# Kernel tuning notes

Hardware: AMD Instinct MI355X
Metric: run time of the kernel (lower is better)

## Reference

```python
import math
import jax
import jax.numpy as jnp
from jax import lax

D_MODEL = 1024
BATCH = 16
SEQ = 4096
DEPTH = 1
DEC_BATCH = 16
DEC_SEQ = 2048

N_META = 16
D_FF = 2816
EPS = 1e-6
H_A = 8
DH_A = 64
DV_A = 2 * DH_A
Q_BLOCK = 128
N_BUCKETS = 32
MAX_DISTANCE = 128
H_R = 16
N_R = 64
C_R = H_R * N_R
R_W = 64
R_A = 64
R_G = 128
LNX_EPS = 64e-5
ATT_QK = H_A * 2 * DH_A
ATT_V = H_A * DV_A
ATT_COLS = 2 * ATT_QK + ATT_V
RW_SIZES = (C_R, C_R, C_R, R_W, R_W, R_A, R_A, R_G)
RW_COLS = sum(RW_SIZES)
GATE_COLS = 2 * D_MODEL
N_IN = ATT_COLS + RW_COLS + GATE_COLS


def _split(x, sizes):
    cuts, acc = [], 0
    for s in sizes[:-1]:
        acc += s
        cuts.append(acc)
    return jnp.split(x, cuts, axis=-1)


def _rmsnorm(x, g):
    xf = x.astype(jnp.float32)
    y = xf * lax.rsqrt(jnp.mean(xf * xf, axis=-1, keepdims=True) + EPS)
    return (y * g.astype(jnp.float32)).astype(x.dtype)


def _swiglu(x, w_gate, w_up, w_down):
    return (jax.nn.silu(x @ w_gate) * (x @ w_up)) @ w_down


def _rel_bucket(rel):
    nb = N_BUCKETS // 2
    max_exact = nb // 2
    n = jnp.abs(rel)
    nf = jnp.maximum(n, 1).astype(jnp.float32)
    large = max_exact + (jnp.log(nf / max_exact) / math.log(MAX_DISTANCE / max_exact) * (nb - max_exact)).astype(jnp.int32)
    large = jnp.minimum(large, nb - 1)
    return (rel > 0).astype(jnp.int32) * nb + jnp.where(n < max_exact, n, large)


def _diff_attention(q, k, v, lam, rel_bias):
    B, L = q.shape[0], q.shape[1]
    n_blk = -(-L // Q_BLOCK)
    Lp = n_blk * Q_BLOCK
    qb = jnp.pad(q, ((0, 0), (0, Lp - L), (0, 0), (0, 0), (0, 0)))
    qb = jnp.moveaxis(qb.reshape(B, n_blk, Q_BLOCK, H_A, 2, DH_A), 1, 0)
    k1, k2 = k[..., 0, :], k[..., 1, :]
    k_pos = jnp.arange(L, dtype=jnp.int32)
    scale = DH_A ** -0.5
    table = rel_bias.astype(jnp.float32)

    def block(args):
        q_blk, start = args
        q_pos = start + jnp.arange(Q_BLOCK, dtype=jnp.int32)
        bias = jnp.transpose(table[_rel_bucket(k_pos[None, :] - q_pos[:, None])], (2, 0, 1))
        s1 = jnp.einsum('bqhd,bkhd->bhqk', q_blk[..., 0, :], k1) * scale + bias
        s2 = jnp.einsum('bqhd,bkhd->bhqk', q_blk[..., 1, :], k2) * scale + bias
        p = jax.nn.softmax(s1, axis=-1) - lam * jax.nn.softmax(s2, axis=-1)
        return jnp.einsum('bhqk,bkhd->bqhd', p, v)

    starts = jnp.arange(n_blk, dtype=jnp.int32) * Q_BLOCK
    out = lax.map(block, (qb, starts))
    return jnp.moveaxis(out, 0, 1).reshape(B, Lp, H_A, DV_A)[:, :L]


def _diff_attn_branch(p, l, P):
    B, L = p.shape[0], p.shape[1]
    q, k, v = _split(p.astype(jnp.float32), (ATT_QK, ATT_QK, ATT_V))
    q = q.reshape(B, L, H_A, 2, DH_A)
    k = k.reshape(B, L, H_A, 2, DH_A)
    v = v.reshape(B, L, H_A, DV_A)
    lam_init = 0.8 - 0.6 * math.exp(-0.3 * l)
    lam = (jnp.exp(jnp.sum(P['attn_lambda_q1'][l].astype(jnp.float32) * P['attn_lambda_k1'][l]))
           - jnp.exp(jnp.sum(P['attn_lambda_q2'][l].astype(jnp.float32) * P['attn_lambda_k2'][l])) + lam_init)
    o = _diff_attention(q, k, v, lam, P['rel_bias'])
    o = _rmsnorm(o, P['attn_subln'][l]) * (1.0 - lam_init)
    return o.reshape(B, L, ATT_V) @ P['w_attn_branch'][l]


def _centred_shift_mix(p, mu_prev, mu_next):
    prev = jnp.pad(p, ((0, 0), (1, 0), (0, 0)))[:, :-1]
    nxt = jnp.pad(p, ((0, 0), (0, 1), (0, 0)))[:, 1:]
    return p + mu_prev * (prev - p) + mu_next * (nxt - p)


def _wkv7_scan(r, w, k, v, a, b, reverse):
    def step(S, inp):
        r_t, w_t, k_t, v_t, a_t, b_t = inp
        sa = jnp.einsum('bhvk,bhk->bhv', S, a_t)
        S = S * w_t[:, :, None, :] + sa[..., None] * b_t[:, :, None, :] + v_t[..., None] * k_t[:, :, None, :]
        return S, jnp.einsum('bhvk,bhk->bhv', S, r_t)

    xs = tuple(jnp.moveaxis(t, 1, 0) for t in (r, w, k, v, a, b))
    S0 = jnp.zeros((r.shape[0], H_R, N_R, N_R), jnp.float32)
    _, ys = lax.scan(step, S0, xs, reverse=reverse)
    return jnp.moveaxis(ys, 0, 1)


def _rwkv7_direction(rh, vh, k, kk, wd, ad, w0, w2, a0, a2, k_a, r_k, reverse):
    B, L = k.shape[0], k.shape[1]
    logw = -jax.nn.softplus(-(w0 + jnp.tanh(wd) @ w2)) - 0.5
    decay = jnp.exp(-jnp.exp(logw)).reshape(B, L, H_R, N_R)
    a = jax.nn.sigmoid(a0 + ad @ a2)
    kd = (k * (1.0 + (a - 1.0) * k_a)).reshape(B, L, H_R, N_R)
    ah = a.reshape(B, L, H_R, N_R)
    y = _wkv7_scan(rh, decay, kd, vh, -kk, kk * ah, reverse)
    bonus = jnp.sum(rh * kd * r_k, axis=-1, keepdims=True) * vh
    return y, bonus


def _rwkv7_branch(p, l, P):
    B, L = p.shape[0], p.shape[1]
    p = _centred_shift_mix(p.astype(jnp.float32), P['rw_mu_prev'][l], P['rw_mu_next'][l])
    r, k, v, wd_f, wd_b, ad_f, ad_b, gd = _split(p, RW_SIZES)
    g = jax.nn.sigmoid(gd) @ P['rw_g2'][l]
    kk = (k * P['rw_k_k'][l]).reshape(B, L, H_R, N_R)
    kk = kk / jnp.maximum(jnp.sqrt(jnp.sum(kk * kk, axis=-1, keepdims=True)), 1e-12)
    rh = r.reshape(B, L, H_R, N_R)
    vh = v.reshape(B, L, H_R, N_R)
    y_f, bonus_f = _rwkv7_direction(rh, vh, k, kk, wd_f, ad_f, P['rw_w0'][l, 0], P['rw_w2'][l, 0],
                                    P['rw_a0'][l, 0], P['rw_a2'][l, 0], P['rw_k_a'][l], P['rw_r_k'][l], False)
    y_b, bonus_b = _rwkv7_direction(rh, vh, k, kk, wd_b, ad_b, P['rw_w0'][l, 1], P['rw_w2'][l, 1],
                                    P['rw_a0'][l, 1], P['rw_a2'][l, 1], P['rw_k_a'][l], P['rw_r_k'][l], True)
    y = y_f + y_b
    mu = jnp.mean(y, axis=-1, keepdims=True)
    var = jnp.mean(jnp.square(y - mu), axis=-1, keepdims=True)
    y = ((y - mu) * lax.rsqrt(var + LNX_EPS)).reshape(B, L, C_R) * P['rw_lnx_w'][l] + P['rw_lnx_b'][l]
    y = y + (bonus_f + bonus_b).reshape(B, L, C_R)
    return (y * g) @ P['w_rw_branch'][l]


def _layer(x, l, P):
    dt = x.dtype
    h = x + (0.5 * _swiglu(_rmsnorm(x, P['ffn1_norm'][l]), P['ffn1_w_gate'][l], P['ffn1_w_up'][l], P['ffn1_w_down'][l])).astype(dt)
    u = _rmsnorm(h, P['mix_norm'][l])
    p_att, p_rw, p_gate = _split(u @ P['w_in'][l], (ATT_COLS, RW_COLS, GATE_COLS))
    y_att = _diff_attn_branch(p_att, l, P)
    y_rw = _rwkv7_branch(p_rw, l, P)
    g_att, g_rw = jnp.split(jax.nn.sigmoid(p_gate.astype(jnp.float32)), 2, axis=-1)
    merged = g_att * y_att + g_rw * y_rw
    h = h + (merged @ P['w_out'][l]).astype(dt)
    h = h + (0.5 * _swiglu(_rmsnorm(h, P['ffn2_norm'][l]), P['ffn2_w_gate'][l], P['ffn2_w_up'][l], P['ffn2_w_down'][l])).astype(dt)
    return h


def _encode(x, P):
    B = x.shape[0]
    meta = jnp.broadcast_to(P['meta_tokens'].astype(x.dtype)[None], (B, N_META, D_MODEL))
    h = jnp.concatenate([meta, x], axis=1)
    for l in range(DEPTH):
        h = _layer(h, l, P)
    return _rmsnorm(h, P['final_norm'])[:, N_META:]


def setup_inputs(seed: int = 0) -> dict:
    key = jax.random.key(seed)
    ks = iter(jax.random.split(key, 48))
    f32 = jnp.float32

    def nrm(shape, scale):
        return jax.random.normal(next(ks), shape, f32) * scale

    def gain(shape):
        return 1.0 + nrm(shape, 0.02)

    def unif(shape, lo, hi):
        return jax.random.uniform(next(ks), shape, f32, lo, hi)

    return {
        'x_prompt': nrm((BATCH, SEQ, D_MODEL), 1.0),
        'x_sample': nrm((DEC_BATCH, DEC_SEQ, D_MODEL), 1.0),
        'meta_tokens': nrm((N_META, D_MODEL), 1.0),
        'rel_bias': nrm((N_BUCKETS, H_A), 0.5),
        'ffn1_norm': gain((DEPTH, D_MODEL)),
        'ffn1_w_gate': nrm((DEPTH, D_MODEL, D_FF), D_MODEL ** -0.5),
        'ffn1_w_up': nrm((DEPTH, D_MODEL, D_FF), D_MODEL ** -0.5),
        'ffn1_w_down': nrm((DEPTH, D_FF, D_MODEL), D_FF ** -0.5),
        'mix_norm': gain((DEPTH, D_MODEL)),
        'w_in': nrm((DEPTH, D_MODEL, N_IN), D_MODEL ** -0.5),
        'attn_lambda_q1': nrm((DEPTH, DH_A), 0.1),
        'attn_lambda_k1': nrm((DEPTH, DH_A), 0.1),
        'attn_lambda_q2': nrm((DEPTH, DH_A), 0.1),
        'attn_lambda_k2': nrm((DEPTH, DH_A), 0.1),
        'attn_subln': gain((DEPTH, DV_A)),
        'w_attn_branch': nrm((DEPTH, ATT_V, D_MODEL), ATT_V ** -0.5),
        'rw_mu_prev': unif((DEPTH, RW_COLS), 0.0, 0.5),
        'rw_mu_next': unif((DEPTH, RW_COLS), 0.0, 0.5),
        'rw_w0': unif((DEPTH, 2, C_R), -6.0, -1.0),
        'rw_w2': nrm((DEPTH, 2, R_W, C_R), 0.5 * R_W ** -0.5),
        'rw_a0': nrm((DEPTH, 2, C_R), 0.5),
        'rw_a2': nrm((DEPTH, 2, R_A, C_R), 0.5 * R_A ** -0.5),
        'rw_g2': nrm((DEPTH, R_G, C_R), R_G ** -0.5),
        'rw_k_k': 0.85 + nrm((DEPTH, C_R), 0.02),
        'rw_k_a': gain((DEPTH, C_R)),
        'rw_r_k': nrm((DEPTH, H_R, N_R), 0.1),
        'rw_lnx_w': gain((DEPTH, C_R)),
        'rw_lnx_b': nrm((DEPTH, C_R), 0.02),
        'w_rw_branch': nrm((DEPTH, C_R, D_MODEL), C_R ** -0.5),
# ... rest of the reference not shown
```

## Files before the change

### kernel.hip

```cpp
#include <hip/hip_runtime.h>
#include <hip/hip_cooperative_groups.h>
#include <stdint.h>
#include <string.h>
#include <stdio.h>
namespace cg = cooperative_groups;

typedef unsigned short u16;
typedef short bf16x8 __attribute__((ext_vector_type(8)));
typedef float f32x16 __attribute__((ext_vector_type(16)));
typedef float f32x4 __attribute__((ext_vector_type(4)));
typedef float f32x2 __attribute__((ext_vector_type(2)));
typedef unsigned u32x4 __attribute__((ext_vector_type(4)));
typedef unsigned u32x2 __attribute__((ext_vector_type(2)));
typedef __bf16 bf16x2_t __attribute__((ext_vector_type(2)));
typedef _Float16 f16x2_t __attribute__((ext_vector_type(2)));

#define NIN 8576
#define FFD 2816
#define EPSN 1e-6f
#define LOG2E 1.4426950408889634f
#define NGROUPS 6
#define PH_PER_G 13
#define NPHASES (1 + NGROUPS * PH_PER_G)
#define MAXROWS 16512

struct Params {
  const float *x_prompt, *x_sample, *meta, *rel_bias, *ffn1_norm, *ffn1_wg, *ffn1_wu, *ffn1_wd, *mix_norm, *w_in;
  const float *lq1, *lk1, *lq2, *lk2, *subln, *w_attn, *mu_prev, *mu_next, *rw_w0, *rw_w2, *rw_a0, *rw_a2, *rw_g2;
  const float *k_k, *k_a, *r_k, *lnx_w, *lnx_b, *w_rw, *w_out, *ffn2_norm, *ffn2_wg, *ffn2_wu, *ffn2_wd, *final_norm;
  float* out;
  u16 *W1A, *WD1, *WIN, *WATT, *WRW, *WOUT, *W2A, *WD2, *W2F, *W2B, *A2F, *A2B, *G2T;
  float* lut; int* cnt; float* lam; unsigned* bar;
  float* H; u16 *HB, *ACT, *P, *RKV, *DIR0, *DIR1, *G, *O, *MERGED, *Y0, *Y1, *F;
  float *ss0, *ss1, *ss2, *ss3;
};

typedef const Params __attribute__((address_space(4))) CP;
struct Grp { int nseq, L, S, M; const float* x; float* out; };

__device__ __forceinline__ Grp get_grp(CP& p, int g) {
  Grp r;
  if (g < 4) { r.nseq = 4; r.L = 4112; r.S = 4096; r.x = p.x_prompt + (size_t)g * 4 * 4096 * 1024; r.out = p.out + (size_t)g * 4 * 4096 * 1024; }
  else { r.nseq = 8; r.L = 2064; r.S = 2048; r.x = p.x_sample + (size_t)(g - 4) * 8 * 2048 * 1024; r.out = p.out + (size_t)16 * 4096 * 1024 + (size_t)(g - 4) * 8 * 2048 * 1024; }
  r.M = r.nseq * r.L;
  return r;
}

__device__ __forceinline__ int ltid() { int t = threadIdx.x; asm volatile("" : "+v"(t)); return t; }
__device__ __forceinline__ unsigned pk_bf16(float a, float b) {
  f32x2 v = {a, b};
  bf16x2_t r = __builtin_convertvector(v, bf16x2_t);
  return __builtin_bit_cast(unsigned, r);
}
__device__ __forceinline__ float bf_lo(unsigned u) { return __uint_as_float(u << 16); }
__device__ __forceinline__ float bf_hi(unsigned u) { return __uint_as_float(u & 0xffff0000u); }
__device__ __forceinline__ unsigned pk_f16(float a, float b) {
  f32x2 v = {a, b};
  f16x2_t r = __builtin_convertvector(v, f16x2_t);
  return __builtin_bit_cast(unsigned, r);
}
__device__ __forceinline__ float h_lo(unsigned u) { f16x2_t r = __builtin_bit_cast(f16x2_t, u); return (float)r.x; }
__device__ __forceinline__ float h_hi(unsigned u) { f16x2_t r = __builtin_bit_cast(f16x2_t, u); return (float)r.y; }
__device__ __forceinline__ u16 bf16_1(float a) { return (u16)(pk_bf16(a, 0.f) & 0xffffu); }
__device__ __forceinline__ float sigm(float x) { return 1.f / (1.f + __expf(-x)); }
__device__ __forceinline__ float wave_sum(float v) {
#pragma unroll
  for (int o = 32; o > 0; o >>= 1) v += __shfl_xor(v, o);
  return v;
}
template <int CTRL> __device__ __forceinline__ float dppf(float x) {
  return __int_as_float(__builtin_amdgcn_update_dpp(0, __float_as_int(x), CTRL, 0xf, 0xf, true));
}
__device__ __forceinline__ float reduce8(float x) {
  x += dppf<0xB1>(x);
  x += dppf<0x4E>(x);
  x += dppf<0x141>(x);
  return x;
}
__device__ __forceinline__ float reduce4(float x) {
  x += dppf<0xB1>(x);
  x += dppf<0x4E>(x);
  return x;
}

__device__ void prep_transpose(const float* __restrict__ src, int K, int N, u16* __restrict__ dst,
// ... 307 lines not shown

__device__ __forceinline__ void epi_adir(const f32x16 (&acc)[2][2], int nbase, int tbase, int M, CP& p, int dir) {
  const int lane = ltid() & 63, l32 = lane & 31, h = lane >> 5;
  const int head = nbase >> 6;
  u16* DIR = dir ? p.DIR1 : p.DIR0;
  const float* a0 = p.rw_a0 + dir * 1024;
#pragma unroll
  for (int tb = 0; tb < 2; ++tb) {
    const int tok = tbase + tb * 32 + l32;
    const bool valid = tok < M;
    const int tk = valid ? tok : M - 1;
    const size_t rec = ((size_t)tk * 16 + head) * 192;
    float nsq = 0.f;
#pragma unroll
    for (int nb = 0; nb < 2; ++nb)
#pragma unroll
      for (int i = 0; i < 4; ++i) {
        const int c = nb * 32 + 8 * i + 4 * h;
        const u32x2 kr = *(const u32x2*)(DIR + rec + 64 + c);
        const f32x4 kkw = *(const f32x4*)(p.k_k + nbase + c);
        const float q0 = h_lo(kr.x) * kkw[0], q1 = h_hi(kr.x) * kkw[1], q2 = h_lo(kr.y) * kkw[2], q3 = h_hi(kr.y) * kkw[3];
        nsq += q0 * q0 + q1 * q1 + q2 * q2 + q3 * q3;
      }
    nsq += __shfl_xor(nsq, 32);
    const float inv = 1.f / fmaxf(sqrtf(nsq), 1e-12f);
    if (valid) {
#pragma unroll
      for (int nb = 0; nb < 2; ++nb)
#pragma unroll
        for (int i = 0; i < 4; ++i) {
          const int c = nb * 32 + 8 * i + 4 * h;
          const u32x2 kr = *(const u32x2*)(DIR + rec + 64 + c);
          const float kv[4] = {h_lo(kr.x), h_hi(kr.x), h_lo(kr.y), h_hi(kr.y)};
          const f32x4 kkw = *(const f32x4*)(p.k_k + nbase + c);
          const f32x4 kaw = *(const f32x4*)(p.k_a + nbase + c);
          const f32x4 a0v = *(const f32x4*)(a0 + nbase + c);
          float kk[4], kd[4], bp[4];
#pragma unroll
          for (int j = 0; j < 4; ++j) {
            const float k = kv[j];
            kk[j] = k * kkw[j] * inv;
            const float aa = sigm(a0v[j] + acc[nb][tb][4 * i + j]);
            kd[j] = k * (1.f + (aa - 1.f) * kaw[j]);
            bp[j] = -kk[j] * aa;
          }
          if (dir == 0) *(u32x2*)(p.RKV + rec + 64 + c) = (u32x2){pk_f16(kk[0], kk[1]), pk_f16(kk[2], kk[3])};
          *(u32x2*)(DIR + rec + 64 + c) = (u32x2){pk_f16(kd[0], kd[1]), pk_f16(kd[2], kd[3])};
          *(u32x2*)(DIR + rec + 128 + c) = (u32x2){pk_f16(bp[0], bp[1]), pk_f16(bp[2], bp[3])};
        }
    }
  }
}

__device__ void scan_task(CP& p, const Grp& G, int task, char* lds) {
  const int half = task & 1, dir = (task >> 1) & 1, head = (task >> 2) & 15, s = task >> 6;
  float* buf = (float*)lds;
  const u16* rkv = p.RKV;
  const u16* dr = dir ? p.DIR1 : p.DIR0;
  u16* Y = dir ? p.Y1 : p.Y0;
  const int tid = ltid();
  const int row = half * 32 + (tid >> 3), kc = tid & 7;
  const int L = G.L, nch = L >> 4;
  u32x4 pre[3];
  auto issue = [&](int c) {
#pragma unroll
    for (int i = 0; i < 3; ++i) {
      const int id = tid + 256 * i, st = id / 48, ci = id - st * 48;
      const int n = c * 16 + st, t = dir ? L - 1 - n : n;
      const size_t rec = ((size_t)(s * L + t) * 16 + head) * 192;
      const u16* src = ci < 24 ? rkv + rec + ci * 8 : dr + rec + (ci - 24) * 8;
      pre[i] = *(const u32x4*)src;
    }
  };
  auto commit = [&](int b) {
#pragma unroll
    for (int i = 0; i < 3; ++i) {
      const int id = tid + 256 * i, st = id / 48, ci = id - st * 48;
      const int sec = ci >> 3;
      const int base = sec >= 3 ? (sec - 1) * 64 : (sec == 0 ? 64 : (sec == 1 ? 0 : 320));
      float f[8];
#pragma unroll
      for (int e = 0; e < 4; ++e) { f[2 * e] = h_lo(pre[i][e]); f[2 * e + 1] = h_hi(pre[i][e]); }
      if (sec == 3) {
#pragma unroll
        for (int e = 0; e < 8; ++e) f[e] = __expf(-f[e]);
      }
      float* d = buf + b * 6144 + st * 384 + base + (ci & 7) * 8;
      *(f32x4*)d = (f32x4){f[0], f[1], f[2], f[3]};
      *(f32x4*)(d + 4) = (f32x4){f[4], f[5], f[6], f[7]};
    }
  };
  float S[8];
#pragma unroll
  for (int i = 0; i < 8; ++i) S[i] = 0.f;
  __syncthreads();
  issue(0);
  commit(0);
  __syncthreads();
  for (int c = 0; c < nch; ++c) {
    if (c + 1 < nch) issue(c + 1);
    const float* b = buf + (c & 1) * 6144;
#pragma unroll 4
    for (int st = 0; st < 16; ++st) {
      const float* q = b + st * 384 + kc * 8;
      const f32x4 kk0 = *(const f32x4*)(q), kk1 = *(const f32x4*)(q + 4);
      const f32x4 r0 = *(const f32x4*)(q + 64), r1 = *(const f32x4*)(q + 68);
      const f32x4 w0 = *(const f32x4*)(q + 128), w1 = *(const f32x4*)(q + 132);
      const f32x4 d0 = *(const f32x4*)(q + 192), d1 = *(const f32x4*)(q + 196);
      const f32x4 b0 = *(const f32x4*)(q + 256), b1 = *(const f32x4*)(q + 260);
      const float vv = b[st * 384 + 320 + row];
      float sa = 0.f;
#pragma unroll
      for (int i = 0; i < 4; ++i) { sa += S[i] * kk0[i]; sa += S[4 + i] * kk1[i]; }
      sa = reduce8(sa);
      float y = 0.f;
#pragma unroll
      for (int i = 0; i < 4; ++i) {
        S[i] = S[i] * w0[i] + (sa * b0[i] + vv * d0[i]);
        S[4 + i] = S[4 + i] * w1[i] + (sa * b1[i] + vv * d1[i]);
        y += S[i] * r0[i];
        y += S[4 + i] * r1[i];
      }
      y = reduce8(y);
      if (kc == 0) {
        const int n = c * 16 + st, t = dir ? L - 1 - n : n;
        Y[(size_t)(s * L + t) * 1024 + head * 64 + row] = bf16_1(y);
      }
    }
    if (c + 1 < nch) commit((c + 1) & 1);
    __syncthreads();
  }
}

__device__ void attn_tile(CP& p, const Grp& G, int s, int hd, int qb, char* lds, float lam) {
  const int tid = ltid(), lane = tid & 63, wave = tid >> 6, l32 = lane & 31, h = lane >> 5;
  const int L = G.L;
  const u16* Pb = p.P + (size_t)s * L * NIN;
  float* lutl = (float*)(lds + 24576);
  char* qfl = lds + 26624 + tid * 16;
  __syncthreads();
  for (int i = tid; i < 511; i += 256) lutl[i] = p.lut[hd * 512 + i];
  const int q = qb * 128 + wave * 32 + l32;
  const int qc = q < L ? q : L - 1;
  const int qw0 = qb * 128 + wave * 32;
  u16* odst = p.O + (size_t)(s * L + qc) * 1024 + hd * 128;
  const int kkey = tid >> 3, kch = tid & 7;
  const int kldo = kkey * 128 + ((kch ^ ((kkey >> 1) & 7)) << 4);
  int vkey[2], vdvc[2], vwo0[2], vwo1[2];
#pragma unroll
  for (int i = 0; i < 2; ++i) {
    const int c = tid + 256 * i;
    vkey[i] = (c & 15) + 16 * ((c >> 6) & 1);
    vdvc[i] = ((c >> 4) & 3) + 4 * (c >> 7);
    const int key = vkey[i];
    const int pos = (key & 16) | ((key & 4) << 1) | ((key & 8) >> 1) | (key & 3);
    const int chunk = pos >> 3, inb = (pos & 7) * 2;
    vwo0[i] = vdvc[i] * 512 + ((chunk ^ ((2 * vdvc[i]) & 3)) << 4) + inb;
    vwo1[i] = vdvc[i] * 512 + ((chunk ^ ((2 * vdvc[i] + 1) & 3)) << 4) + inb;
  }
  const int ntile = (L + 31) >> 5;
#pragma unroll 1
  for (int br = 0; br < 2; ++br) {
#pragma unroll
    for (int ks = 0; ks < 4; ++ks) {
      const u32x4 raw = *(const u32x4*)(Pb + (size_t)qc * NIN + hd * 128 + br * 64 + ks * 16 + h * 8);
      u32x4 sc;
#pragma unroll
      for (int e = 0; e < 4; ++e) sc[e] = pk_bf16(bf_lo(raw[e]) * 0.125f, bf_hi(raw[e]) * 0.125f);
      *(u32x4*)(qfl + ks * 4096) = sc;
    }
    const u16* kp = Pb + 1024 + hd * 128 + br * 64 + kch * 8;
    u32x4 rk, rv[2];
    auto issue = [&](int kt0) {
      int kr = kt0 + kkey; kr = kr < L ? kr : L - 1;
      rk = *(const u32x4*)(kp + (size_t)kr * NIN);
#pragma unroll
      for (int i = 0; i < 2; ++i) {
        int vr = kt0 + vkey[i]; vr = vr < L ? vr : L - 1;
        rv[i] = *(const u32x4*)(Pb + (size_t)vr * NIN + 2048 + hd * 128 + vdvc[i] * 8);
      }
    };
    auto commit = [&](int b) {
      char* st = lds + b * 12288;
      *(u32x4*)(st + kldo) = rk;
#pragma unroll
      for (int i = 0; i < 2; ++i) {
        char* vb = st + 4096;
#pragma unroll
        for (int e = 0; e < 8; ++e) {
          const unsigned wv = rv[i][e >> 1];
          const u16 val = (e & 1) ? (u16)(wv >> 16) : (u16)(wv & 0xffffu);
          *(u16*)(vb + (e < 4 ? vwo0[i] : vwo1[i]) + e * 64) = val;
        }
      }
    };
    f32x16 O[4];
#pragma unroll
    for (int mb = 0; mb < 4; ++mb)
#pragma unroll
      for (int r = 0; r < 16; ++r) O[mb][r] = 0.f;
    float mrun = -1e30f, lrun = 0.f;
    issue(0);
    commit(0);
    __syncthreads();
    const float cneg = lutl[0], cpos = lutl[510];
    for (int kt = 0; kt < ntile; ++kt) {
      const int kt0 = kt * 32;
      if (kt + 1 < ntile) issue(kt0 + 32);
      const char* st = lds + (kt & 1) * 12288;
      f32x16 sacc;
#pragma unroll
      for (int r = 0; r < 16; ++r) sacc[r] = 0.f;
#pragma unroll
      for (int ks = 0; ks < 4; ++ks) {
        const bf16x8 kf = *(const bf16x8*)(st + l32 * 128 + (((ks * 2 + h) ^ ((l32 >> 1) & 7)) << 4));
        const bf16x8 qv = *(const bf16x8*)(qfl + ks * 4096);
        sacc = __builtin_amdgcn_mfma_f32_32x32x16_bf16(kf, qv, sacc, 0, 0, 0);
      }
      const bool farneg = (kt0 + 31) <= (qw0 - 128);
      const bool farpos = kt0 >= (qw0 + 31 + 128);
      float mx = -1e30f;
      if (farneg || farpos) {
        const float cv = farneg ? cneg : cpos;
#pragma unroll
        for (int r = 0; r < 16; ++r) { sacc[r] = sacc[r] * LOG2E + cv; }
      } else {
#pragma unroll
        for (int r = 0; r < 16; ++r) {
          const int key = kt0 + 8 * (r >> 2) + 4 * h + (r & 3);
          int d = key - q + 255;
          d = d < 0 ? 0 : (d > 510 ? 510 : d);
          sacc[r] = sacc[r] * LOG2E + lutl[d];
        }
      }
      if (kt0 + 32 > L) {
#pragma unroll
        for (int r = 0; r < 16; ++r) {
          const int key = kt0 + 8 * (r >> 2) + 4 * h + (r & 3);
          if (key >= L) sacc[r] = -INFINITY;
        }
      }
#pragma unroll
      for (int r = 0; r < 16; ++r) mx = fmaxf(mx, sacc[r]);
      mx = fmaxf(mx, __shfl_xor(mx, 32));
      const float mnew = fmaxf(mrun, mx);
      const float alpha = __builtin_amdgcn_exp2f(mrun - mnew);
      mrun = mnew;
      float ps = 0.f;
#pragma unroll
      for (int r = 0; r < 16; ++r) { sacc[r] = __builtin_amdgcn_exp2f(sacc[r] - mnew); ps += sacc[r]; }
      lrun = lrun * alpha + ps;
      if (__any(alpha != 1.f)) {
#pragma unroll
        for (int mb = 0; mb < 4; ++mb)
#pragma unroll
          for (int r = 0; r < 16; ++r) O[mb][r] *= alpha;
      }
      bf16x8 pf[2];
#pragma unroll
      for (int s2 = 0; s2 < 2; ++s2) {
        u32x4 w;
#pragma unroll
        for (int e = 0; e < 4; ++e) w[e] = pk_bf16(sacc[8 * s2 + 2 * e], sacc[8 * s2 + 2 * e + 1]);
        pf[s2] = __builtin_bit_cast(bf16x8, w);
      }
#pragma unroll
      for (int mb = 0; mb < 4; ++mb)
#pragma unroll
        for (int s2 = 0; s2 < 2; ++s2) {
          const int vr = mb * 32 + l32;
          const bf16x8 vf = *(const bf16x8*)(st + 4096 + vr * 64 + (((2 * s2 + h) ^ ((vr >> 2) & 3)) << 4));
          O[mb] = __builtin_amdgcn_mfma_f32_32x32x16_bf16(vf, pf[s2], O[mb], 0, 0, 0);
          if (s2 == 1 && (mb & 1)) __builtin_amdgcn_sched_barrier(0);
        }
      if (kt + 1 < ntile) commit((kt + 1) & 1);
      __syncthreads();
    }
    const float lt = lrun + __shfl_xor(lrun, 32);
    if (br == 0) {
      const float i1 = 1.f / lt;
#pragma unroll
      for (int mb = 0; mb < 4; ++mb)
#pragma unroll
        for (int i = 0; i < 4; ++i)
          if (q < L) *(u32x2*)(odst + mb * 32 + 8 * i + 4 * h) = (u32x2){pk_bf16(O[mb][4 * i] * i1, O[mb][4 * i + 1] * i1), pk_bf16(O[mb][4 * i + 2] * i1, O[mb][4 * i + 3] * i1)};
    } else {
      const float i2 = lam / lt;
      float ssq = 0.f;
#pragma unroll
      for (int mb = 0; mb < 4; ++mb)
#pragma unroll
        for (int i = 0; i < 4; ++i) {
          u32x2 w = {0, 0};
          if (q < L) w = *(const u32x2*)(odst + mb * 32 + 8 * i + 4 * h);
          const float o0 = bf_lo(w.x) - O[mb][4 * i] * i2, o1v = bf_hi(w.x) - O[mb][4 * i + 1] * i2, o2 = bf_lo(w.y) - O[mb][4 * i + 2] * i2, o3 = bf_hi(w.y) - O[mb][4 * i + 3] * i2;
          O[mb][4 * i] = o0; O[mb][4 * i + 1] = o1v; O[mb][4 * i + 2] = o2; O[mb][4 * i + 3] = o3;
          ssq += o0 * o0 + o1v * o1v + o2 * o2 + o3 * o3;
        }
      ssq += __shfl_xor(ssq, 32);
      const float rn = rsqrtf(ssq * (1.f / 128.f) + EPSN) * 0.8f;
      if (q < L) {
        u16* dst = p.O + (size_t)(s * L + q) * 1024 + hd * 128;
#pragma unroll
        for (int mb = 0; mb < 4; ++mb)
#pragma unroll
          for (int i = 0; i < 4; ++i) {
            const int dv = mb * 32 + 8 * i + 4 * h;
            const f32x4 g = *(const f32x4*)(p.subln + dv);
            *(u32x2*)(dst + dv) = (u32x2){pk_bf16(O[mb][4 * i] * rn * g.x, O[mb][4 * i + 1] * rn * g.y),
                                          pk_bf16(O[mb][4 * i + 2] * rn * g.z, O[mb][4 * i + 3] * rn * g.w)};
          }
      }
    }
  }
}

__device__ void phase_mixer(CP& p, const Grp& G, int g, char* lds) {
  const int nscan = G.nseq * 64;
  for (int t = blockIdx.x; t < nscan; t += gridDim.x) scan_task(p, G, t, lds);
  const int nqb = (G.L + 127) >> 7;
  const int natt = G.nseq * 8 * nqb;
  const float lam = p.lam[0];
  int* shw = (int*)(lds + 65536 - 16);
  while (true) {
    __syncthreads();
    if (ltid() == 0) *shw = atomicAdd(p.cnt + g, 1);
    __syncthreads();
    const int t = *shw;
    if (t >= natt) break;
    const int qb = t % nqb, r = t / nqb, hd = r & 7, s = r >> 3;
    attn_tile(p, G, s, hd, qb, lds, lam);
  }
}

__device__ void phase_post(CP& p, const Grp& G) {
  const int lane = ltid() & 63;
  const int nw = gridDim.x * 4;
  const int c0 = lane * 16, head = lane >> 2, hc = (lane & 3) * 16;
  for (int row = blockIdx.x * 4 + (ltid() >> 6); row < G.M; row += nw) {
    float y[16];
    {
      const u32x4 a0 = *(const u32x4*)(p.Y0 + (size_t)row * 1024 + c0), a1 = *(const u32x4*)(p.Y0 + (size_t)row * 1024 + c0 + 8);
      const u32x4 b0 = *(const u32x4*)(p.Y1 + (size_t)row * 1024 + c0), b1 = *(const u32x4*)(p.Y1 + (size_t)row * 1024 + c0 + 8);
#pragma unroll
      for (int e = 0; e < 4; ++e) {
        y[2 * e] = bf_lo(a0[e]) + bf_lo(b0[e]); y[2 * e + 1] = bf_hi(a0[e]) + bf_hi(b0[e]);
        y[8 + 2 * e] = bf_lo(a1[e]) + bf_lo(b1[e]); y[8 + 2 * e + 1] = bf_hi(a1[e]) + bf_hi(b1[e]);
      }
    }
    float s1 = 0.f;
#pragma unroll
    for (int e = 0; e < 16; ++e) s1 += y[e];
    s1 = reduce4(s1);
    const float mu = s1 * (1.f / 64.f);
    float s2 = 0.f;
#pragma unroll
    for (int e = 0; e < 16; ++e) { const float d = y[e] - mu; s2 += d * d; }
    s2 = reduce4(s2);
    const float rstd = rsqrtf(s2 * (1.f / 64.f) + 64e-5f);
    const size_t rec = ((size_t)row * 16 + head) * 192 + hc;
    float rr[16], vv[16], kd[16];
    {
      const u32x4 r0 = *(const u32x4*)(p.RKV + rec), r1 = *(const u32x4*)(p.RKV + rec + 8);
      const u32x4 v0 = *(const u32x4*)(p.RKV + rec + 128), v1 = *(const u32x4*)(p.RKV + rec + 136);
      const u32x4 f0 = *(const u32x4*)(p.DIR0 + rec + 64), f1 = *(const u32x4*)(p.DIR0 + rec + 72);
      const u32x4 g0 = *(const u32x4*)(p.DIR1 + rec + 64), g1 = *(const u32x4*)(p.DIR1 + rec + 72);
#pragma unroll
      for (int e = 0; e < 4; ++e) {
        rr[2 * e] = h_lo(r0[e]); rr[2 * e + 1] = h_hi(r0[e]); rr[8 + 2 * e] = h_lo(r1[e]); rr[8 + 2 * e + 1] = h_hi(r1[e]);
        vv[2 * e] = h_lo(v0[e]); vv[2 * e + 1] = h_hi(v0[e]); vv[8 + 2 * e] = h_lo(v1[e]); vv[8 + 2 * e + 1] = h_hi(v1[e]);
        kd[2 * e] = h_lo(f0[e]) + h_lo(g0[e]); kd[2 * e + 1] = h_hi(f0[e]) + h_hi(g0[e]);
        kd[8 + 2 * e] = h_lo(f1[e]) + h_lo(g1[e]); kd[8 + 2 * e + 1] = h_hi(f1[e]) + h_hi(g1[e]);
// ... 68 lines not shown
  }
  nloc = mine > 0u ? mine : 1u; nx = cnt > 0u ? cnt : 1u;
}
__device__ __forceinline__ void xcd_barrier(const XcdBarrier& b) {
  asm volatile("s_waitcnt vmcnt(0)" ::: "memory");
  __syncthreads();
  if (threadIdx.x == 0) {
    unsigned* bar = b.bar;
    __builtin_amdgcn_s_waitcnt(0);
    unsigned nloc = b.st[0], nx = b.st[1];
    if (nloc == 0u) { xcd_barrier_complete(bar, b.x, nloc, nx); b.st[0] = nloc; b.st[1] = nx; }
    const unsigned old = xb_add(&bar[XB_XSUB(b.x)], 1u);
    const unsigned gen = old / nloc;
    if (old + 1u == (gen + 1u) * nloc) {
      __builtin_amdgcn_fence(__ATOMIC_RELEASE, "agent");
      asm volatile("s_waitcnt vmcnt(0)" ::: "memory");
      const unsigned og = xb_add(&bar[XB_TOP], 1u);
      const unsigned tg = og / nx;
      if (og + 1u == (tg + 1u) * nx) xb_add(&bar[XB_TOPGEN], 1u);
      else XB_SPIN(xb_ld(&bar[XB_TOPGEN]) == tg, bar);
      __builtin_amdgcn_fence(__ATOMIC_ACQUIRE, "agent");
      xb_add(&bar[XB_XGEN(b.x)], 1u);
      asm volatile("s_waitcnt vmcnt(0)" ::: "memory");
    } else {
      XB_SPIN(xb_ld(&bar[XB_XGEN(b.x)]) == gen, bar);
      __builtin_amdgcn_fence(__ATOMIC_ACQUIRE, "agent");
      asm volatile("s_waitcnt vmcnt(0)" ::: "memory");
    }
  }
  __syncthreads();
}

__device__ void run_phase(CP& p, int ph, char* lds) {
  if (ph == 0) { phase_prep(p, lds); return; }
  const int g = (ph - 1) / PH_PER_G, k = (ph - 1) - g * PH_PER_G;
  const Grp G = get_grp(p, g);
  const int M = G.M;
  switch (k) {
    case 0: phase_rows(p, G); break;
    case 1:
      gemm_phase(p.HB, 1024, M, p.W1A, 1024, 2 * FFD, lds, [&](const f32x16 (&acc)[2][2], int nb, int tb) { epi_swiglu(acc, nb, tb, M, p.ss0, p.ACT); });
      break;
    case 2:
      gemm_phase(p.ACT, FFD, M, p.WD1, FFD, 1024, lds, [&](const f32x16 (&acc)[2][2], int nb, int tb) { epi_resid<0>(acc, nb, tb, p, G); });
      break;
    case 3:
      gemm_phase(p.HB, 1024, M, p.WIN, 1024, NIN, lds, [&](const f32x16 (&acc)[2][2], int nbase, int tbase) {
        const int lane = ltid() & 63, l32 = lane & 31, h = lane >> 5;
#pragma unroll
        for (int tb = 0; tb < 2; ++tb) {
          const int tok = tbase + tb * 32 + l32;
          if (tok < M) {
            const float rs = rsqrtf(p.ss1[tok] * (1.f / 1024.f) + EPSN);
            u16* dst = p.P + (size_t)tok * NIN + nbase + 4 * h;
#pragma unroll
            for (int nb = 0; nb < 2; ++nb)
#pragma unroll
              for (int i = 0; i < 4; ++i)
                *(u32x2*)(dst + nb * 32 + 8 * i) = (u32x2){pk_bf16(acc[nb][tb][4 * i] * rs, acc[nb][tb][4 * i + 1] * rs),
                                                           pk_bf16(acc[nb][tb][4 * i + 2] * rs, acc[nb][tb][4 * i + 3] * rs)};
          }
        }
      });
      break;
    case 4: phase_mix(p, G); break;
    case 5:
      gemm_phase(p.F, 384, M, p.W2F, 64, 1024, lds, [&](const f32x16 (&acc)[2][2], int nb, int tb) { epi_decay(acc, nb, tb, M, p.rw_w0, p.DIR0); });
      gemm_phase(p.F + 64, 384, M, p.W2B, 64, 1024, lds, [&](const f32x16 (&acc)[2][2], int nb, int tb) { epi_decay(acc, nb, tb, M, p.rw_w0 + 1024, p.DIR1); });
      gemm_phase(p.F + 128, 384, M, p.A2F, 64, 1024, lds, [&](const f32x16 (&acc)[2][2], int nb, int tb) { epi_adir(acc, nb, tb, M, p, 0); });
      gemm_phase(p.F + 192, 384, M, p.A2B, 64, 1024, lds, [&](const f32x16 (&acc)[2][2], int nb, int tb) { epi_adir(acc, nb, tb, M, p, 1); });
      gemm_phase(p.F + 256, 384, M, p.G2T, 128, 1024, lds, [&](const f32x16 (&acc)[2][2], int nbase, int tbase) {
        const int lane = ltid() & 63, l32 = lane & 31, h = lane >> 5;
#pragma unroll
        for (int tb = 0; tb < 2; ++tb) {
          const int tok = tbase + tb * 32 + l32;
          if (tok < M) {
            u16* dst = p.G + (size_t)tok * 1024 + nbase + 4 * h;
#pragma unroll
            for (int nb = 0; nb < 2; ++nb)
#pragma unroll
              for (int i = 0; i < 4; ++i)
                *(u32x2*)(dst + nb * 32 + 8 * i) = (u32x2){pk_bf16(acc[nb][tb][4 * i], acc[nb][tb][4 * i + 1]), pk_bf16(acc[nb][tb][4 * i + 2], acc[nb][tb][4 * i + 3])};
          }
        }
      });
      break;
    case 6: phase_mixer(p, G, g, lds); break;
    case 7: phase_post(p, G); break;
    case 8: {
      const int nN = 8, nM = (M + 127) >> 7, nt = nN * nM;
      const int wave = ltid() >> 6;
      const int lane = ltid() & 63, l32 = lane & 31, h = lane >> 5;
      const int xcd = blockIdx.x & 7, g8 = gridDim.x >> 3;
      const int tq = nt >> 3, trm = nt & 7;
      const int tstart = xcd < trm ? xcd * (tq + 1) : trm * (tq + 1) + (xcd - trm) * tq;
      const int tcnt = tq + (xcd < trm ? 1 : 0);
      for (int off = blockIdx.x >> 3; off < tcnt; off += g8) {
        const int id = tstart + off, nig = 8 * nN, grp = id / nig, fm = grp * 8;
        const int gsz = (nM - fm) < 8 ? (nM - fm) : 8, idl = id - grp * nig;
        const int tm = fm + idl % gsz, tn = idl / gsz;
        const int nbase = tn * 128 + (wave & 1) * 64, tbase = tm * 128 + (wave >> 1) * 64;
#pragma unroll 1
        for (int pass = 0; pass < 2; ++pass) {
          f32x16 acc[2][2];
          zero_acc(acc);
          gemm_kloop(acc, pass ? p.HB : p.O, 1024, M, tm * 128, pass ? p.WRW : p.WATT, 1024, tn * 128, 1024, lds);
#pragma unroll
          for (int tb = 0; tb < 2; ++tb) {
            const int tok = tbase + tb * 32 + l32;
            if (tok < M) {
              const u16* gp = p.P + (size_t)tok * NIN + 6528 + pass * 1024 + nbase + 4 * h;
              u16* dst = p.MERGED + (size_t)tok * 1024 + nbase + 4 * h;
#pragma unroll
// ... 37 lines not shown
  if (threadIdx.x == 0) xb_words = make_uint4(0u, 0u, 0u, 0u);
  __syncthreads();
  const XcdBarrier xb = xcd_barrier_post(pp->bar, (volatile LAS unsigned*)&xb_words);
  for (int ph = ph_lo; ph < ph_hi; ++ph) {
    run_phase(*pp, ph, lds);
    if (coop && ph + 1 < ph_hi) {
      if (ph == 0) cg::this_grid().sync();
      else xcd_barrier(xb);
    }
  }
}

extern "C" void kernel_launch(void* const* d_in, const int* in_sizes, int n_in, void* d_out, int out_size, void* d_ws,
                              size_t ws_size, hipStream_t stream) {
  Params p;
  memset(&p, 0, sizeof(p));
  const float** f = (const float**)&p;
  for (int i = 0; i < 35; ++i) f[i] = (const float*)d_in[i];
  p.out = (float*)d_out;
  char* w = (char*)d_ws;
  size_t off = 0;
  auto alloc = [&](size_t bytes) { char* r = w + off; off += (bytes + 255) & ~(size_t)255; return r; };
  p.W1A = (u16*)alloc((size_t)2 * FFD * 1024 * 2);
  p.WD1 = (u16*)alloc((size_t)1024 * FFD * 2);
  p.WIN = (u16*)alloc((size_t)NIN * 1024 * 2);
  p.WATT = (u16*)alloc((size_t)1024 * 1024 * 2);
  p.WRW = (u16*)alloc((size_t)1024 * 1024 * 2);
  p.WOUT = (u16*)alloc((size_t)1024 * 1024 * 2);
  p.W2A = (u16*)alloc((size_t)2 * FFD * 1024 * 2);
  p.WD2 = (u16*)alloc((size_t)1024 * FFD * 2);
  p.W2F = (u16*)alloc((size_t)1024 * 64 * 2);
  p.W2B = (u16*)alloc((size_t)1024 * 64 * 2);
  p.A2F = (u16*)alloc((size_t)1024 * 64 * 2);
  p.A2B = (u16*)alloc((size_t)1024 * 64 * 2);
  p.G2T = (u16*)alloc((size_t)1024 * 128 * 2);
  p.lut = (float*)alloc(8 * 512 * 4);
  p.cnt = (int*)alloc(256);
  p.lam = (float*)alloc(256);
  p.bar = (unsigned*)alloc(XCD_BAR_WORDS * 4);
  const size_t R = MAXROWS;
  p.H = (float*)alloc(R * 1024 * 4);
  p.HB = (u16*)alloc(R * 1024 * 2);
  p.ACT = (u16*)alloc(R * FFD * 2);
  p.Y0 = p.ACT;
  p.Y1 = p.ACT + R * 1024;
  p.F = p.ACT + R * 2048;
  p.P = (u16*)alloc(R * NIN * 2);
  p.RKV = (u16*)alloc(R * 16 * 192 * 2);
  p.DIR0 = (u16*)alloc(R * 16 * 192 * 2);
  p.DIR1 = (u16*)alloc(R * 16 * 192 * 2);
  p.G = (u16*)alloc(R * 1024 * 2);
  p.O = (u16*)alloc(R * 1024 * 2);
  p.MERGED = (u16*)alloc(R * 1024 * 2);
  p.ss0 = (float*)alloc(R * 4);
  p.ss1 = (float*)alloc(R * 4);
  p.ss2 = (float*)alloc(R * 4);
  p.ss3 = (float*)alloc(R * 4);
  if (off > ws_size) { fprintf(stderr, "workspace too small: need %zu have %zu\n", off, ws_size); return; }
  static int grid_blocks = 0;
  if (!grid_blocks) {
    int dev = 0, cus = 0, per_cu = 0;
    hipGetDevice(&dev);
    hipDeviceGetAttribute(&cus, hipDeviceAttributeMultiprocessorCount, dev);
    hipOccupancyMaxActiveBlocksPerMultiprocessor(&per_cu, mega, 256, 0);
    per_cu = 2;
    grid_blocks = cus * per_cu;
  }
  hipMemsetAsync(p.bar, 0, XCD_BAR_WORDS * 4, stream);
  int ph_lo = 0, ph_hi = NPHASES, coop = 1;
  void* args[] = {&p, &ph_lo, &ph_hi, &coop};
  hipError_t e = hipLaunchCooperativeKernel((void*)mega, dim3(grid_blocks), dim3(256), args, 0, stream);
  if (e != hipSuccess) fprintf(stderr, "cooperative launch failed: %s (grid %d)\n", hipGetErrorString(e), grid_blocks);
}
```

Measured before the change: 21.29 ms.

## Write V transposed in projection epilogue, triple-buffer attention via direct LDS loads, split scan per group

The W_in GEMM epilogue now writes the attention V columns into a separate transposed, permuted buffer (VT), so the attention tile can stage K and V with direct global-to-LDS 16-byte loads into a 3-stage ring instead of register loads followed by scattered 16-bit LDS stores. This is meant to remove the per-element V transpose in LDS and the full __syncthreads between tiles, replacing them with vmcnt waits and s_barrier. Separately, the RWKV scan is templated on lanes per row so the shorter sample group uses 4 lanes per row over 256 tasks, with split accumulators and raised wave priority. The trade-offs are strided scalar 16-bit global stores in the GEMM epilogue, an extra workspace buffer, and more LDS use.

```diff
diff --git a/kernel.hip b/kernel.hip
--- a/kernel.hip
+++ b/kernel.hip
@@ -30,7 +30,7 @@
   const float *k_k, *k_a, *r_k, *lnx_w, *lnx_b, *w_rw, *w_out, *ffn2_norm, *ffn2_wg, *ffn2_wu, *ffn2_wd, *final_norm;
   float* out;
   u16 *W1A, *WD1, *WIN, *WATT, *WRW, *WOUT, *W2A, *WD2, *W2F, *W2B, *A2F, *A2B, *G2T;
-  float* lut; int* cnt; float* lam; unsigned* bar;
+  float* lut; int* cnt; float* lam; unsigned* bar; u16* VT;
   float* H; u16 *HB, *ACT, *P, *RKV, *DIR0, *DIR1, *G, *O, *MERGED, *Y0, *Y1, *F;
   float *ss0, *ss1, *ss2, *ss3;
 };
@@ -444,14 +444,17 @@
   }
 }
 
+template <int LPR>
 __device__ void scan_task(CP& p, const Grp& G, int task, char* lds) {
-  const int half = task & 1, dir = (task >> 1) & 1, head = (task >> 2) & 15, s = task >> 6;
+  constexpr int KPL = 64 / LPR, RPB = 256 / LPR, NSPLIT = 64 / RPB;
+  const int part = task % NSPLIT, t1 = task / NSPLIT;
+  const int dir = t1 & 1, head = (t1 >> 1) & 15, s = t1 >> 5;
   float* buf = (float*)lds;
   const u16* rkv = p.RKV;
   const u16* dr = dir ? p.DIR1 : p.DIR0;
   u16* Y = dir ? p.Y1 : p.Y0;
   const int tid = ltid();
-  const int row = half * 32 + (tid >> 3), kc = tid & 7;
+  const int row = part * RPB + tid / LPR, kc = tid % LPR;
   const int L = G.L, nch = L >> 4;
   u32x4 pre[3];
   auto issue = [&](int c) {
@@ -482,38 +485,49 @@
       *(f32x4*)(d + 4) = (f32x4){f[4], f[5], f[6], f[7]};
     }
   };
-  float S[8];
-#pragma unroll
-  for (int i = 0; i < 8; ++i) S[i] = 0.f;
+  float S[KPL];
+#pragma unroll
+  for (int i = 0; i < KPL; ++i) S[i] = 0.f;
   __syncthreads();
   issue(0);
   commit(0);
   __syncthreads();
+  __builtin_amdgcn_s_setprio(3);
   for (int c = 0; c < nch; ++c) {
     if (c + 1 < nch) issue(c + 1);
     const float* b = buf + (c & 1) * 6144;
 #pragma unroll 4
     for (int st = 0; st < 16; ++st) {
-      const float* q = b + st * 384 + kc * 8;
-      const f32x4 kk0 = *(const f32x4*)(q), kk1 = *(const f32x4*)(q + 4);
-      const f32x4 r0 = *(const f32x4*)(q + 64), r1 = *(const f32x4*)(q + 68);
-      const f32x4 w0 = *(const f32x4*)(q + 128), w1 = *(const f32x4*)(q + 132);
-      const f32x4 d0 = *(const f32x4*)(q + 192), d1 = *(const f32x4*)(q + 196);
-      const f32x4 b0 = *(const f32x4*)(q + 256), b1 = *(const f32x4*)(q + 260);
+      const float* q = b + st * 384 + kc * KPL;
+      f32x4 kk[KPL / 4], rr[KPL / 4], ww[KPL / 4], dd[KPL / 4], bb[KPL / 4];
+#pragma unroll
+      for (int j = 0; j < KPL / 4; ++j) {
+        kk[j] = *(const f32x4*)(q + 4 * j);
+        rr[j] = *(const f32x4*)(q + 64 + 4 * j);
+        ww[j] = *(const f32x4*)(q + 128 + 4 * j);
+        dd[j] = *(const f32x4*)(q + 192 + 4 * j);
+        bb[j] = *(const f32x4*)(q + 256 + 4 * j);
+      }
       const float vv = b[st * 384 + 320 + row];
-      float sa = 0.f;
-#pragma unroll
-      for (int i = 0; i < 4; ++i) { sa += S[i] * kk0[i]; sa += S[4 + i] * kk1[i]; }
-      sa = reduce8(sa);
-      float y = 0.f;
-#pragma unroll
-      for (int i = 0; i < 4; ++i) {
-        S[i] = S[i] * w0[i] + (sa * b0[i] + vv * d0[i]);
-        S[4 + i] = S[4 + i] * w1[i] + (sa * b1[i] + vv * d1[i]);
-        y += S[i] * r0[i];
-        y += S[4 + i] * r1[i];
-      }
-      y = reduce8(y);
+      float sa0 = 0.f, sa1 = 0.f;
+#pragma unroll
+      for (int j = 0; j < KPL / 4; ++j) {
+        sa0 += S[4 * j] * kk[j][0]; sa1 += S[4 * j + 1] * kk[j][1];
+        sa0 += S[4 * j + 2] * kk[j][2]; sa1 += S[4 * j + 3] * kk[j][3];
+      }
+      float sa = sa0 + sa1;
+      sa = LPR == 8 ? reduce8(sa) : reduce4(sa);
+      float y0 = 0.f, y1 = 0.f;
+#pragma unroll
+      for (int j = 0; j < KPL / 4; ++j)
+#pragma unroll
+        for (int e = 0; e < 4; ++e) {
+          const float sn = S[4 * j + e] * ww[j][e] + (sa * bb[j][e] + vv * dd[j][e]);
+          S[4 * j + e] = sn;
+          if (e & 1) y1 += sn * rr[j][e]; else y0 += sn * rr[j][e];
+        }
+      float y = y0 + y1;
+      y = LPR == 8 ? reduce8(y) : reduce4(y);
       if (kc == 0) {
         const int n = c * 16 + st, t = dir ? L - 1 - n : n;
         Y[(size_t)(s * L + t) * 1024 + head * 64 + row] = bf16_1(y);
@@ -522,34 +536,29 @@
     if (c + 1 < nch) commit((c + 1) & 1);
     __syncthreads();
   }
+  __builtin_amdgcn_s_setprio(0);
 }
 
 __device__ void attn_tile(CP& p, const Grp& G, int s, int hd, int qb, char* lds, float lam) {
   const int tid = ltid(), lane = tid & 63, wave = tid >> 6, l32 = lane & 31, h = lane >> 5;
-  const int L = G.L;
+  const int L = G.L, Lp = (G.L + 31) & ~31;
   const u16* Pb = p.P + (size_t)s * L * NIN;
-  float* lutl = (float*)(lds + 24576);
-  char* qfl = lds + 26624 + tid * 16;
+  float* lutl = (float*)(lds + 36864);
+  char* qfl = lds + 38912 + tid * 16;
   __syncthreads();
   for (int i = tid; i < 511; i += 256) lutl[i] = p.lut[hd * 512 + i];
   const int q = qb * 128 + wave * 32 + l32;
   const int qc = q < L ? q : L - 1;
   const int qw0 = qb * 128 + wave * 32;
   u16* odst = p.O + (size_t)(s * L + qc) * 1024 + hd * 128;
-  const int kkey = tid >> 3, kch = tid & 7;
-  const int kldo = kkey * 128 + ((kch ^ ((kkey >> 1) & 7)) << 4);
-  int vkey[2], vdvc[2], vwo0[2], vwo1[2];
+  const int kkey = tid >> 3, kch = (tid & 7) ^ ((kkey >> 1) & 7);
+  const u16* vsrc[2];
 #pragma unroll
   for (int i = 0; i < 2; ++i) {
-    const int c = tid + 256 * i;
-    vkey[i] = (c & 15) + 16 * ((c >> 6) & 1);
-    vdvc[i] = ((c >> 4) & 3) + 4 * (c >> 7);
-    const int key = vkey[i];
-    const int pos = (key & 16) | ((key & 4) << 1) | ((key & 8) >> 1) | (key & 3);
-    const int chunk = pos >> 3, inb = (pos & 7) * 2;
-    vwo0[i] = vdvc[i] * 512 + ((chunk ^ ((2 * vdvc[i]) & 3)) << 4) + inb;
-    vwo1[i] = vdvc[i] * 512 + ((chunk ^ ((2 * vdvc[i] + 1) & 3)) << 4) + inb;
-  }
+    const int c = tid + 256 * i, dv = c >> 2, c4 = (c & 3) ^ ((dv >> 2) & 3);
+    vsrc[i] = p.VT + ((size_t)(s * 1024 + hd * 128 + dv) * Lp) + c4 * 8;
+  }
+  const unsigned lds0 = __builtin_amdgcn_readfirstlane((unsigned)(uintptr_t)(LAS char*)lds + wave * 1024);
   const int ntile = (L + 31) >> 5;
 #pragma unroll 1
   for (int br = 0; br < 2; ++br) {
@@ -562,29 +571,13 @@
       *(u32x4*)(qfl + ks * 4096) = sc;
     }
     const u16* kp = Pb + 1024 + hd * 128 + br * 64 + kch * 8;
-    u32x4 rk, rv[2];
-    auto issue = [&](int kt0) {
+    auto stage = [&](int kt) {
+      const int kt0 = kt * 32;
+      const unsigned sb = lds0 + (kt % 3) * 12288;
       int kr = kt0 + kkey; kr = kr < L ? kr : L - 1;
-      rk = *(const u32x4*)(kp + (size_t)kr * NIN);
-#pragma unroll
-      for (int i = 0; i < 2; ++i) {
-        int vr = kt0 + vkey[i]; vr = vr < L ? vr : L - 1;
-        rv[i] = *(const u32x4*)(Pb + (size_t)vr * NIN + 2048 + hd * 128 + vdvc[i] * 8);
-      }
-    };
-    auto commit = [&](int b) {
-      char* st = lds + b * 12288;
-      *(u32x4*)(st + kldo) = rk;
-#pragma unroll
-      for (int i = 0; i < 2; ++i) {
-        char* vb = st + 4096;
-#pragma unroll
-        for (int e = 0; e < 8; ++e) {
-          const unsigned wv = rv[i][e >> 1];
-          const u16 val = (e & 1) ? (u16)(wv >> 16) : (u16)(wv & 0xffffu);
-          *(u16*)(vb + (e < 4 ? vwo0[i] : vwo1[i]) + e * 64) = val;
-        }
-      }
+      glds16(kp + (size_t)kr * NIN, sb);
+      glds16(vsrc[0] + kt0, sb + 4096);
+      glds16(vsrc[1] + kt0, sb + 8192);
     };
     f32x16 O[4];
 #pragma unroll
@@ -592,14 +585,18 @@
 #pragma unroll
       for (int r = 0; r < 16; ++r) O[mb][r] = 0.f;
     float mrun = -1e30f, lrun = 0.f;
-    issue(0);
-    commit(0);
-    __syncthreads();
+    asm volatile("s_waitcnt vmcnt(0) lgkmcnt(0)" ::: "memory");
+    __builtin_amdgcn_s_barrier();
+    stage(0);
+    if (ntile > 1) stage(1);
     const float cneg = lutl[0], cpos = lutl[510];
     for (int kt = 0; kt < ntile; ++kt) {
       const int kt0 = kt * 32;
-      if (kt + 1 < ntile) issue(kt0 + 32);
-      const char* st = lds + (kt & 1) * 12288;
+      if (kt + 1 < ntile) asm volatile("s_waitcnt vmcnt(3)" ::: "memory");
+      else asm volatile("s_waitcnt vmcnt(0)" ::: "memory");
+      __builtin_amdgcn_s_barrier();
+      if (kt + 2 < ntile) stage(kt + 2);
+      const char* st = lds + (kt % 3) * 12288;
       f32x16 sacc;
 #pragma unroll
       for (int r = 0; r < 16; ++r) sacc[r] = 0.f;
@@ -663,10 +660,7 @@
           const int vr = mb * 32 + l32;
           const bf16x8 vf = *(const bf16x8*)(st + 4096 + vr * 64 + (((2 * s2 + h) ^ ((vr >> 2) & 3)) << 4));
           O[mb] = __builtin_amdgcn_mfma_f32_32x32x16_bf16(vf, pf[s2], O[mb], 0, 0, 0);
-          if (s2 == 1 && (mb & 1)) __builtin_amdgcn_sched_barrier(0);
-        }
-      if (kt + 1 < ntile) commit((kt + 1) & 1);
-      __syncthreads();
+        }
     }
     const float lt = lrun + __shfl_xor(lrun, 32);
     if (br == 0) {
@@ -692,15 +686,14 @@
       ssq += __shfl_xor(ssq, 32);
       const float rn = rsqrtf(ssq * (1.f / 128.f) + EPSN) * 0.8f;
       if (q < L) {
-        u16* dst = p.O + (size_t)(s * L + q) * 1024 + hd * 128;
 #pragma unroll
         for (int mb = 0; mb < 4; ++mb)
 #pragma unroll
           for (int i = 0; i < 4; ++i) {
             const int dv = mb * 32 + 8 * i + 4 * h;
             const f32x4 g = *(const f32x4*)(p.subln + dv);
-            *(u32x2*)(dst + dv) = (u32x2){pk_bf16(O[mb][4 * i] * rn * g.x, O[mb][4 * i + 1] * rn * g.y),
-                                          pk_bf16(O[mb][4 * i + 2] * rn * g.z, O[mb][4 * i + 3] * rn * g.w)};
+            *(u32x2*)(odst + dv) = (u32x2){pk_bf16(O[mb][4 * i] * rn * g.x, O[mb][4 * i + 1] * rn * g.y),
+                                           pk_bf16(O[mb][4 * i + 2] * rn * g.z, O[mb][4 * i + 3] * rn * g.w)};
           }
       }
     }
@@ -708,8 +701,8 @@
 }
 
 __device__ void phase_mixer(CP& p, const Grp& G, int g, char* lds) {
-  const int nscan = G.nseq * 64;
-  for (int t = blockIdx.x; t < nscan; t += gridDim.x) scan_task(p, G, t, lds);
+  if (G.nseq == 4) { for (int t = blockIdx.x; t < 256; t += gridDim.x) scan_task<8>(p, G, t, lds); }
+  else { for (int t = blockIdx.x; t < 256; t += gridDim.x) scan_task<4>(p, G, t, lds); }
   const int nqb = (G.L + 127) >> 7;
   const int natt = G.nseq * 8 * nqb;
   const float lam = p.lam[0];
@@ -884,13 +877,27 @@
           const int tok = tbase + tb * 32 + l32;
           if (tok < M) {
             const float rs = rsqrtf(p.ss1[tok] * (1.f / 1024.f) + EPSN);
-            u16* dst = p.P + (size_t)tok * NIN + nbase + 4 * h;
-#pragma unroll
-            for (int nb = 0; nb < 2; ++nb)
-#pragma unroll
-              for (int i = 0; i < 4; ++i)
-                *(u32x2*)(dst + nb * 32 + 8 * i) = (u32x2){pk_bf16(acc[nb][tb][4 * i] * rs, acc[nb][tb][4 * i + 1] * rs),
-                                                           pk_bf16(acc[nb][tb][4 * i + 2] * rs, acc[nb][tb][4 * i + 3] * rs)};
+            if (nbase >= 2048 && nbase < 3072) {
+              const int s = tok / G.L, t = tok - s * G.L;
+              const int Lp = (G.L + 31) & ~31;
+              const int pos = (t & ~12) | ((t & 4) << 1) | ((t & 8) >> 1);
+              u16* vt = p.VT + ((size_t)(s * 1024 + (nbase - 2048)) * Lp) + pos;
+#pragma unroll
+              for (int nb = 0; nb < 2; ++nb)
+#pragma unroll
+                for (int r = 0; r < 16; ++r) {
+                  const int dvl = nb * 32 + 8 * (r >> 2) + 4 * h + (r & 3);
+                  vt[(size_t)dvl * Lp] = bf16_1(acc[nb][tb][r] * rs);
+                }
+            } else {
+              u16* dst = p.P + (size_t)tok * NIN + nbase + 4 * h;
+#pragma unroll
+              for (int nb = 0; nb < 2; ++nb)
+#pragma unroll
+                for (int i = 0; i < 4; ++i)
+                  *(u32x2*)(dst + nb * 32 + 8 * i) = (u32x2){pk_bf16(acc[nb][tb][4 * i] * rs, acc[nb][tb][4 * i + 1] * rs),
+                                                             pk_bf16(acc[nb][tb][4 * i + 2] * rs, acc[nb][tb][4 * i + 3] * rs)};
+            }
           }
         }
       });
@@ -1034,6 +1041,7 @@
   p.G = (u16*)alloc(R * 1024 * 2);
   p.O = (u16*)alloc(R * 1024 * 2);
   p.MERGED = (u16*)alloc(R * 1024 * 2);
+  p.VT = (u16*)alloc((size_t)8 * 8 * 128 * 2080 * 2);
   p.ss0 = (float*)alloc(R * 4);
   p.ss1 = (float*)alloc(R * 4);
   p.ss2 = (float*)alloc(R * 4);
```

Result: faster. 20.21 ms (-5.1%).
